# Kernel optimization log

Hardware: AMD Instinct MI355X
Metric: run time of the kernel (lower is better)

Reference implementation:

```python
import jax, jax.numpy as jnp
from jax import lax

D_MODEL = 1024
BATCH = 4
SEQ = 8192
DEPTH = 2

N_HEADS = 16
HEAD_DIM = D_MODEL // N_HEADS
HD = N_HEADS * HEAD_DIM
ROT_DIM = HEAD_DIM // 4
ROPE_THETA = 500000.0
Q_BLOCK = 128
N_KV_GROUPS = 2
HEADS_PER_GROUP = N_HEADS // N_KV_GROUPS
CMP_LEN = 32
CMP_STRIDE = 16
CMP_HIDDEN = 256
SLC_LEN = 64
SLC_TOPK = 16
WIN = 512
D_FF = 2816
CONV_W = 3
N_A_LAYERS = (DEPTH + 1) // 2
N_B_LAYERS = DEPTH // 2
RMS_EPS = 1e-6
NEG = -1e30
FORCED_SCORE = 1e6
FORGET_BIAS = 3.0


def rms_norm(x, g):
    xf = x.astype(jnp.float32)
    y = xf * lax.rsqrt(jnp.mean(xf * xf, axis=-1, keepdims=True) + RMS_EPS)
    return (y * g.astype(jnp.float32)).astype(x.dtype)


def partial_rope(x, pos):
    half = ROT_DIM // 2
    inv = ROPE_THETA ** (-jnp.arange(half, dtype=jnp.float32) * (2.0 / ROT_DIM))
    ang = pos.astype(jnp.float32)[..., None] * inv
    cos = jnp.cos(ang)[..., None, :]
    sin = jnp.sin(ang)[..., None, :]
    xf = x.astype(jnp.float32)
    x1 = xf[..., :half]
    x2 = xf[..., half:ROT_DIM]
    out = jnp.concatenate([x1 * cos - x2 * sin, x2 * cos + x1 * sin, xf[..., ROT_DIM:]], axis=-1)
    return out.astype(x.dtype)


def forgetting_attention(xn, w_in, b_f, q_gain, k_gain, w_out):
    B, T, _ = xn.shape
    proj = xn @ w_in
    q = rms_norm(proj[..., :HD].reshape(B, T, N_HEADS, HEAD_DIM), q_gain)
    k = rms_norm(proj[..., HD:2 * HD].reshape(B, T, N_HEADS, HEAD_DIM), k_gain)
    v = proj[..., 2 * HD:3 * HD].reshape(B, T, N_HEADS, HEAD_DIM)
    log_f = jax.nn.log_sigmoid((proj[..., 3 * HD:] + b_f).astype(jnp.float32))
    c = jnp.cumsum(log_f, axis=1).transpose(0, 2, 1)
    q = q.transpose(0, 2, 1, 3)
    k = k.transpose(0, 2, 1, 3)
    v = v.transpose(0, 2, 1, 3)
    scale = HEAD_DIM ** -0.5
    kpos = jnp.arange(T)

    def block(i):
        q0 = i * Q_BLOCK
        qb = lax.dynamic_slice_in_dim(q, q0, Q_BLOCK, axis=2)
        cb = lax.dynamic_slice_in_dim(c, q0, Q_BLOCK, axis=2)
        s = jnp.einsum('bhqd,bhkd->bhqk', qb, k, preferred_element_type=jnp.float32) * scale
        s = s + cb[..., :, None] - c[..., None, :]
        qpos = q0 + jnp.arange(Q_BLOCK)
        s = jnp.where(kpos[None, :] <= qpos[:, None], s, -jnp.inf)
        p = jax.nn.softmax(s, axis=-1)
        return jnp.einsum('bhqk,bhkd->bqhd', p.astype(v.dtype), v)

    o = lax.map(block, jnp.arange(T // Q_BLOCK))
    o = jnp.moveaxis(o, 0, 1).reshape(B, T, HD)
    return o @ w_out


def conv_ffn(xn, w_up, conv_w, conv_b, w_down):
    T = xn.shape[1]
    u = xn @ w_up
    u_pad = jnp.pad(u, ((0, 0), (CONV_W - 1, 0), (0, 0)))
    c = sum((conv_w[j] * u_pad[:, j:j + T] for j in range(CONV_W)), conv_b)
    gate, val = jnp.split(c, 2, axis=-1)
    return (jax.nn.silu(gate) * val) @ w_down


def shared_kv(h, positions, kv_norm, kv_w, kc_pe, vc_pe, kc_w1, kc_w2, vc_w1, vc_w2, kc_gain, ks_gain, kw_gain):
    B, T, _ = h.shape
    hn = rms_norm(h, kv_norm)
    parts = (hn @ kv_w).reshape(B, T, 6, N_KV_GROUPS, HEAD_DIM)
    kc_raw, vc_raw = parts[:, :, 0], parts[:, :, 1]
    ks, vs = parts[:, :, 2], parts[:, :, 3]
    kw, vw = parts[:, :, 4], parts[:, :, 5]
    n_cmp = (T - CMP_LEN) // CMP_STRIDE + 1
    starts = jnp.arange(n_cmp) * CMP_STRIDE
    idx = starts[:, None] + jnp.arange(CMP_LEN)[None, :]

    def compress(raw, pe, w1, w2):
        blk = raw[:, idx] + pe[None, None, :, None, :]
        blk = jnp.moveaxis(blk, 3, 2).reshape(B, n_cmp, N_KV_GROUPS, CMP_LEN * HEAD_DIM)
        return jax.nn.gelu(blk @ w1) @ w2

    kc = compress(kc_raw, kc_pe, kc_w1, kc_w2)
    vc = compress(vc_raw, vc_pe, vc_w1, vc_w2)
    ends = starts + CMP_LEN - 1
    kc = partial_rope(rms_norm(kc, kc_gain), positions[:, ends])
    ks = partial_rope(rms_norm(ks, ks_gain), positions)
    kw = partial_rope(rms_norm(kw, kw_gain), positions)
    return kc, vc, ks, vs, kw, vw


def native_sparse_attention(xn, positions, kc, vc, ks, vs, kw, vw, w_in, b_gate, q_gain, w_out):
    B, T, _ = xn.shape
    G, HG, dh = N_KV_GROUPS, HEADS_PER_GROUP, HEAD_DIM
    proj = xn @ w_in
    q = partial_rope(rms_norm(proj[..., :HD].reshape(B, T, N_HEADS, dh), q_gain), positions)
    q = q.reshape(B, T, G, HG, dh).transpose(0, 2, 3, 1, 4)
    gates = jax.nn.sigmoid((proj[..., HD:] + b_gate).astype(jnp.float32)).reshape(B, T, 3, G, HG)
    n_cmp = kc.shape[1]
    n_slc = T // SLC_LEN
    top_k = min(SLC_TOPK, n_slc)
    kc_g = kc.transpose(0, 2, 1, 3)
    vc_g = vc.transpose(0, 2, 1, 3)
    ks_blk = ks.transpose(0, 2, 1, 3).reshape(B, G, n_slc, SLC_LEN * dh)
    vs_blk = vs.transpose(0, 2, 1, 3).reshape(B, G, n_slc, SLC_LEN * dh)
    pad = ((0, 0), (0, 0), (WIN, 0), (0, 0))
    kw_pad = jnp.pad(kw.transpose(0, 2, 1, 3), pad)
    vw_pad = jnp.pad(vw.transpose(0, 2, 1, 3), pad)
    cmp_start = jnp.arange(n_cmp) * CMP_STRIDE
    cmp_end = cmp_start + CMP_LEN - 1
    slc_start = jnp.arange(n_slc) * SLC_LEN
    overlap = jnp.maximum(jnp.minimum(cmp_start[:, None] + CMP_LEN, slc_start[None, :] + SLC_LEN)
                          - jnp.maximum(cmp_start[:, None], slc_start[None, :]), 0).astype(jnp.float32) / CMP_LEN
    scale = dh ** -0.5
    bidx = jnp.arange(B)[:, None, None]
    gidx = jnp.arange(G)[None, :, None]
    jb = jnp.arange(n_slc)

    def block(i):
        q0 = i * Q_BLOCK
        qpos = q0 + jnp.arange(Q_BLOCK)
        qb = lax.dynamic_slice_in_dim(q, q0, Q_BLOCK, axis=3)
        s_c = jnp.einsum('bghqd,bgkd->bghqk', qb, kc_g, preferred_element_type=jnp.float32) * scale
        m_c = cmp_end[None, :] <= qpos[:, None]
        s_c = jnp.where(m_c, s_c, NEG)
        e_c = jnp.exp(s_c - jnp.max(s_c, axis=-1, keepdims=True)) * m_c
        p_c = e_c / jnp.maximum(jnp.sum(e_c, axis=-1, keepdims=True), 1.0)
        o_c = jnp.einsum('bghqk,bgkd->bqghd', p_c.astype(vc_g.dtype), vc_g)
        imp = jnp.einsum('bghqk,kn->bgqn', p_c, overlap)
        cur = qpos // SLC_LEN
        forced = (jb[None, :] == 0) | (jb[None, :] == cur[:, None]) | (jb[None, :] == cur[:, None] - 1)
        eligible = slc_start[None, :] <= qpos[:, None]
        score = jnp.where(eligible, jnp.where(forced, FORCED_SCORE, imp), NEG)
        _, sel = lax.top_k(score, top_k)
        flat = sel.reshape(B, G, Q_BLOCK * top_k)
        k_sel = ks_blk[bidx, gidx, flat].reshape(B, G, Q_BLOCK, top_k * SLC_LEN, dh)
        v_sel = vs_blk[bidx, gidx, flat].reshape(B, G, Q_BLOCK, top_k * SLC_LEN, dh)
        tok = (sel[..., None] * SLC_LEN + jnp.arange(SLC_LEN)).reshape(B, G, Q_BLOCK, top_k * SLC_LEN)
        m_s = tok <= qpos[None, None, :, None]
        s_s = jnp.einsum('bghqd,bgqkd->bghqk', qb, k_sel, preferred_element_type=jnp.float32) * scale
        p_s = jax.nn.softmax(jnp.where(m_s[:, :, None], s_s, -jnp.inf), axis=-1)
        o_s = jnp.einsum('bghqk,bgqkd->bqghd', p_s.astype(v_sel.dtype), v_sel)
        k_win = lax.dynamic_slice_in_dim(kw_pad, q0, WIN + Q_BLOCK, axis=2)
        v_win = lax.dynamic_slice_in_dim(vw_pad, q0, WIN + Q_BLOCK, axis=2)
        kpos = q0 - WIN + jnp.arange(WIN + Q_BLOCK)
        dist = qpos[:, None] - kpos[None, :]
        m_w = (dist >= 0) & (dist < WIN) & (kpos[None, :] >= 0)
        s_w = jnp.einsum('bghqd,bgkd->bghqk', qb, k_win, preferred_element_type=jnp.float32) * scale
        p_w = jax.nn.softmax(jnp.where(m_w, s_w, -jnp.inf), axis=-1)
        o_w = jnp.einsum('bghqk,bgkd->bqghd', p_w.astype(v_win.dtype), v_win)
        g = lax.dynamic_slice_in_dim(gates, q0, Q_BLOCK, axis=1)[..., None]
        o = g[:, :, 0] * o_c + g[:, :, 1] * o_s + g[:, :, 2] * o_w
        return o.astype(xn.dtype)

    o = lax.map(block, jnp.arange(T // Q_BLOCK))
    o = jnp.moveaxis(o, 0, 1).reshape(B, T, HD)
    return o @ w_out


def setup_inputs(seed: int = 0) -> dict:
    key = jax.random.key(seed)
    ks = jax.random.split(key, 32)
    f32 = jnp.float32
    nrm = lambda k, shape, s: jax.random.normal(k, shape, f32) * s
    gain = lambda k, shape: 1.0 + 0.02 * jax.random.normal(k, shape, f32)
    D, F, G = D_MODEL, D_FF, N_KV_GROUPS
    return {
        "x": jax.random.normal(ks[0], (BATCH, SEQ, D), f32),
        "positions": jnp.broadcast_to(jnp.arange(SEQ, dtype=jnp.int32), (BATCH, SEQ)),
        "a_norm": gain(ks[1], (N_A_LAYERS, D)),
        "a_w_in": nrm(ks[2], (N_A_LAYERS, D, 3 * HD + N_HEADS), D ** -0.5),
        "a_b_f": FORGET_BIAS + 0.1 * jax.random.normal(ks[3], (N_A_LAYERS, N_HEADS), f32),
        "a_q_gain": gain(ks[4], (N_A_LAYERS, HEAD_DIM)),
        "a_k_gain": gain(ks[5], (N_A_LAYERS, HEAD_DIM)),
        "a_w_out": nrm(ks[6], (N_A_LAYERS, HD, D), HD ** -0.5),
        "kv_norm": gain(ks[7], (D,)),
        "kv_w": nrm(ks[8], (D, 6 * G * HEAD_DIM), D ** -0.5),
        "kc_pe": nrm(ks[9], (CMP_LEN, HEAD_DIM), 0.02),
        "vc_pe": nrm(ks[10], (CMP_LEN, HEAD_DIM), 0.02),
        "kc_w1": nrm(ks[11], (CMP_LEN * HEAD_DIM, CMP_HIDDEN), (CMP_LEN * HEAD_DIM) ** -0.5),
        "kc_w2": nrm(ks[12], (CMP_HIDDEN, HEAD_DIM), CMP_HIDDEN ** -0.5),
        "vc_w1": nrm(ks[13], (CMP_LEN * HEAD_DIM, CMP_HIDDEN), (CMP_LEN * HEAD_DIM) ** -0.5),
        "vc_w2": nrm(ks[14], (CMP_HIDDEN, HEAD_DIM), CMP_HIDDEN ** -0.5),
        "kc_gain": gain(ks[15], (HEAD_DIM,)),
        "ks_gain": gain(ks[16], (HEAD_DIM,)),
        "kw_gain": gain(ks[17], (HEAD_DIM,)),
        "b_norm": gain(ks[18], (N_B_LAYERS, D)),
        "b_w_in": nrm(ks[19], (N_B_LAYERS, D, HD + 3 * N_HEADS), D ** -0.5),
        "b_b_gate": nrm(ks[20], (N_B_LAYERS, 3 * N_HEADS), 0.01),
        "b_q_gain": gain(ks[21], (N_B_LAYERS, HEAD_DIM)),
        "b_w_out": nrm(ks[22], (N_B_LAYERS, HD, D), HD ** -0.5),
        "f_norm": gain(ks[23], (DEPTH, D)),
        "f_w_up": nrm(ks[24], (DEPTH, D, 2 * F), D ** -0.5),
        "f_conv_w": nrm(ks[25], (DEPTH, CONV_W, 2 * F), CONV_W ** -0.5),
        "f_conv_b": nrm(ks[26], (DEPTH, 2 * F), 0.01),
        "f_w_down": nrm(ks[27], (DEPTH, F, D), F ** -0.5),
    }


def reference(x, positions, a_norm, a_w_in, a_b_f, a_q_gain, a_k_gain, a_w_out, kv_norm, kv_w, kc_pe, vc_pe, kc_w1, kc_w2, vc_w1, vc_w2, kc_gain, ks_gain, kw_gain, b_norm, b_w_in, b_b_gate, b_q_gain, b_w_out, f_norm, f_w_up, f_conv_w, f_conv_b, f_w_down):
    h = x
    kv = None
    for layer in range(DEPTH):
        if layer < N_A_LAYERS:
            i = layer
            h = h + forgetting_attention(rms_norm(h, a_norm[i]), a_w_in[i], a_b_f[i], a_q_gain[i], a_k_gain[i], a_w_out[i])
# ... rest of the reference not shown
```

## Files before the change

### kernel.hip

```cpp
#include <hip/hip_runtime.h>
#include <hip/hip_cooperative_groups.h>
#include <stdint.h>
#include <cstdio>
namespace cg = cooperative_groups;

#ifndef N_LAUNCH_SPLIT
#define N_LAUNCH_SPLIT 0
#endif

#define DI __device__ __forceinline__
typedef unsigned short bf16_t;
typedef short bf16x8 __attribute__((ext_vector_type(8)));
typedef short bf16x4 __attribute__((ext_vector_type(4)));
typedef float f32x16 __attribute__((ext_vector_type(16)));
typedef float f32x4 __attribute__((ext_vector_type(4)));
typedef unsigned u32x4 __attribute__((ext_vector_type(4)));
typedef unsigned u32x2 __attribute__((ext_vector_type(2)));

constexpr int T_ = 8192;
constexpr int NTOK = 32768;
constexpr int FF = 2816;
constexpr int NPHASE = 14;
constexpr int SMEM_BYTES = 73728;

struct Params {
  const float* x; const int* pos;
  const float *a_norm, *a_w_in, *a_b_f, *a_q_gain, *a_k_gain, *a_w_out;
  const float *kv_norm, *kv_w, *kc_pe, *vc_pe, *kc_w1, *kc_w2, *vc_w1, *vc_w2, *kc_gain, *ks_gain, *kw_gain;
  const float *b_norm, *b_w_in, *b_b_gate, *b_q_gain, *b_w_out;
  const float *f_norm, *f_w_up, *f_conv_w, *f_conv_b, *f_w_down;
  float* out;
  bf16_t *w_ain, *w_aout, *w_kv, *w_kc1, *w_vc1, *w_kc2, *w_vc2, *w_bin, *w_bout, *w_up0, *w_up1, *w_dn0, *w_dn1;
  bf16_t* hb; float* part; float* lf; float* cc; bf16_t* ob;
  bf16_t *qb, *kb, *vT; bf16_t* act;
  bf16_t *rawc, *ksb, *vsT, *kwb, *vwT, *qn; float* gates; bf16_t *hid, *kcb, *vcT; float* hidp;
};

typedef __bf16 bf16v2 __attribute__((ext_vector_type(2)));
typedef float f32x2 __attribute__((ext_vector_type(2)));
struct KArgs { const void* in[29]; float* out; char* ws; };
DI void fill_params(Params& p, const KArgs& ka) {
  p.x = (const float*)ka.in[0]; p.pos = (const int*)ka.in[1];
  p.a_norm = (const float*)ka.in[2]; p.a_w_in = (const float*)ka.in[3]; p.a_b_f = (const float*)ka.in[4]; p.a_q_gain = (const float*)ka.in[5];
  p.a_k_gain = (const float*)ka.in[6]; p.a_w_out = (const float*)ka.in[7]; p.kv_norm = (const float*)ka.in[8]; p.kv_w = (const float*)ka.in[9];
  p.kc_pe = (const float*)ka.in[10]; p.vc_pe = (const float*)ka.in[11]; p.kc_w1 = (const float*)ka.in[12]; p.kc_w2 = (const float*)ka.in[13];
  p.vc_w1 = (const float*)ka.in[14]; p.vc_w2 = (const float*)ka.in[15]; p.kc_gain = (const float*)ka.in[16]; p.ks_gain = (const float*)ka.in[17];
  p.kw_gain = (const float*)ka.in[18]; p.b_norm = (const float*)ka.in[19]; p.b_w_in = (const float*)ka.in[20]; p.b_b_gate = (const float*)ka.in[21];
  p.b_q_gain = (const float*)ka.in[22]; p.b_w_out = (const float*)ka.in[23]; p.f_norm = (const float*)ka.in[24]; p.f_w_up = (const float*)ka.in[25];
  p.f_conv_w = (const float*)ka.in[26]; p.f_conv_b = (const float*)ka.in[27]; p.f_w_down = (const float*)ka.in[28];
  p.out = ka.out;
  char* wsq = ka.ws;
#define TAKE(bytes) (wsq += (((size_t)(bytes)) + 255) & ~(size_t)255, wsq - ((((size_t)(bytes)) + 255) & ~(size_t)255))
  p.w_ain = (bf16_t*)TAKE((size_t)3200 * 1024 * 2); p.w_aout = (bf16_t*)TAKE((size_t)1024 * 1024 * 2); p.w_kv = (bf16_t*)TAKE((size_t)768 * 1024 * 2);
  p.w_kc1 = (bf16_t*)TAKE((size_t)256 * 2048 * 2); p.w_vc1 = (bf16_t*)TAKE((size_t)256 * 2048 * 2);
  p.w_kc2 = (bf16_t*)TAKE((size_t)128 * 256 * 2); p.w_vc2 = (bf16_t*)TAKE((size_t)128 * 256 * 2);
  p.w_bin = (bf16_t*)TAKE((size_t)1152 * 1024 * 2); p.w_bout = (bf16_t*)TAKE((size_t)1024 * 1024 * 2);
  p.w_up0 = (bf16_t*)TAKE((size_t)5632 * 1024 * 2); p.w_up1 = (bf16_t*)TAKE((size_t)5632 * 1024 * 2);
  p.w_dn0 = (bf16_t*)TAKE((size_t)1024 * FF * 2); p.w_dn1 = (bf16_t*)TAKE((size_t)1024 * FF * 2);
  p.hb = (bf16_t*)TAKE((size_t)NTOK * 1024 * 2); p.part = (float*)TAKE((size_t)NTOK * 16 * 4);
  p.lf = (float*)TAKE((size_t)64 * T_ * 4); p.cc = (float*)TAKE((size_t)64 * T_ * 4);
  p.ob = (bf16_t*)TAKE((size_t)NTOK * 1024 * 2);
  char* R = TAKE((size_t)NTOK * 1024 * 2 * 3);
#undef TAKE
  p.qb = (bf16_t*)R; p.kb = p.qb + (size_t)NTOK * 1024; p.vT = p.kb + (size_t)NTOK * 1024;
  p.act = (bf16_t*)R;
  {
    char* q = R;
    p.qn = (bf16_t*)q; q += (size_t)NTOK * 1024 * 2;
    p.rawc = (bf16_t*)q; q += (size_t)2 * 8 * T_ * 64 * 2;
    p.ksb = (bf16_t*)q; q += (size_t)8 * T_ * 64 * 2;
    p.vsT = (bf16_t*)q; q += (size_t)8 * T_ * 64 * 2;
    p.kwb = (bf16_t*)q; q += (size_t)8 * T_ * 64 * 2;
    p.vwT = (bf16_t*)q; q += (size_t)8 * T_ * 64 * 2;
    p.gates = (float*)q; q += (size_t)NTOK * 48 * 4;
    p.hid = (bf16_t*)q; q += (size_t)2 * 4096 * 256 * 2;
    p.kcb = (bf16_t*)q; q += (size_t)8 * 512 * 64 * 2;
    p.vcT = (bf16_t*)q; q += (size_t)8 * 64 * 512 * 2;
    p.hidp = (float*)q; q += (size_t)2 * 4 * 4096 * 256 * 4;
  }
}

DI bf16_t f2bf(float x) { return __builtin_bit_cast(bf16_t, (__bf16)x); }
DI unsigned pack2(float a, float b) { f32x2 v = {a, b}; return __builtin_bit_cast(unsigned, __builtin_convertvector(v, bf16v2)); }
DI float bf2f(bf16_t v) { return __uint_as_float(((unsigned)v) << 16); }
DI int crow(int i, int h) { return (i & 3) + 8 * (i >> 2) + 4 * h; }
DI f32x16 mfma32(bf16x8 a, bf16x8 b, f32x16 c) { return __builtin_amdgcn_mfma_f32_32x32x16_bf16(a, b, c, 0, 0, 0); }
DI f32x4 mfma16(bf16x8 a, bf16x8 b, f32x4 c) { return __builtin_amdgcn_mfma_f32_16x16x32_bf16(a, b, c, 0, 0, 0); }
DI float row_rstd(const float* part, int row) {
  const f32x4* q = (const f32x4*)(part + (size_t)row * 16);
  f32x4 a = q[0], b = q[1], c = q[2], d = q[3];
  float s = ((a.x + a.y) + (a.z + a.w)) + ((b.x + b.y) + (b.z + b.w)) + ((c.x + c.y) + (c.z + c.w)) + ((d.x + d.y) + (d.z + d.w));
  return rsqrtf(s * (1.0f / 1024.0f) + 1e-6f);
}
DI size_t a_off(int row, int k, int KB) { return (((size_t)((row >> 7) * KB + (k >> 6))) << 13) + ((row & 127) << 6) + (k & 63); }
DI void store_bf4(bf16_t* dst, float a, float b, float c, float d) { u32x2 v; v.x = pack2(a, b); v.y = pack2(c, d); *(u32x2*)dst = v; }

struct WJob { const float* src; bf16_t* dst; const float* gain; int K, Nsrc, Ndst, mode; };
DI WJob get_job(const Params& p, int j) {
  WJob w; w.gain = nullptr; w.mode = 0;
  switch (j) {
    case 0: w.src = p.a_w_in; w.dst = p.w_ain; w.gain = p.a_norm; w.K = 1024; w.Nsrc = 3088; w.Ndst = 3200; break;
    case 1: w.src = p.a_w_out; w.dst = p.w_aout; w.K = 1024; w.Nsrc = 1024; w.Ndst = 1024; break;
    case 2: w.src = p.kv_w; w.dst = p.w_kv; w.gain = p.kv_norm; w.K = 1024; w.Nsrc = 768; w.Ndst = 768; break;
    case 3: w.src = p.kc_w1; w.dst = p.w_kc1; w.K = 2048; w.Nsrc = 256; w.Ndst = 256; break;
    case 4: w.src = p.vc_w1; w.dst = p.w_vc1; w.K = 2048; w.Nsrc = 256; w.Ndst = 256; break;
    case 5: w.src = p.kc_w2; w.dst = p.w_kc2; w.K = 256; w.Nsrc = 64; w.Ndst = 128; break;
    case 6: w.src = p.vc_w2; w.dst = p.w_vc2; w.K = 256; w.Nsrc = 64; w.Ndst = 128; break;
    case 7: w.src = p.b_w_in; w.dst = p.w_bin; w.gain = p.b_norm; w.K = 1024; w.Nsrc = 1072; w.Ndst = 1152; break;
    case 8: w.src = p.b_w_out; w.dst = p.w_bout; w.K = 1024; w.Nsrc = 1024; w.Ndst = 1024; break;
    case 9: w.src = p.f_w_up; w.dst = p.w_up0; w.gain = p.f_norm; w.K = 1024; w.Nsrc = 5632; w.Ndst = 5632; w.mode = 1; break;
    case 10: w.src = p.f_w_up + (size_t)1024 * 5632; w.dst = p.w_up1; w.gain = p.f_norm + 1024; w.K = 1024; w.Nsrc = 5632; w.Ndst = 5632; w.mode = 1; break;
    case 11: w.src = p.f_w_down; w.dst = p.w_dn0; w.K = 2816; w.Nsrc = 1024; w.Ndst = 1024; break;
    default: w.src = p.f_w_down + (size_t)2816 * 1024; w.dst = p.w_dn1; w.K = 2816; w.Nsrc = 1024; w.Ndst = 1024; break;
  }
  return w;
}

DI void prep_load(const WJob& w, int t, int nkt, int tid, f32x4 (&v)[4], int& k0, int& n0d) {
  const int kt = t % nkt, nt = t / nkt;
  k0 = kt << 6; n0d = nt << 6;
  int sbase = n0d;
  if (w.mode == 1) { const int tile = n0d >> 7, half = (n0d >> 6) & 1; sbase = half * FF + tile * 64; }
#pragma unroll
  for (int i = 0; i < 4; ++i) {
    const int kk = (tid >> 4) + 16 * i, col = sbase + (tid & 15) * 4;
    v[i] = (f32x4){0.f, 0.f, 0.f, 0.f};
    if (col < w.Nsrc) v[i] = *(const f32x4*)(w.src + (size_t)(k0 + kk) * w.Nsrc + col);
    const float g = w.gain ? w.gain[k0 + kk] : 1.0f;
    v[i] *= g;
  }
}
DI void prep_lds(float* sT, const f32x4 (&v)[4], int tid) {
#pragma unroll
  for (int i = 0; i < 4; ++i) {
    const int kk = (tid >> 4) + 16 * i, nn = (tid & 15) * 4;
// ... 479 lines not shown
DI void flash_step(f32x16 (&o)[2], float& l, const bf16x8 (&qf)[4], const bf16_t* sK, const bf16_t* sV, const float* sC,
                   int kbase, int tq, float bias0, float inv_l, float* sImpRow, int lane, bool selok = true) {
  const int r = lane & 31, h = lane >> 5;
  constexpr float SC = 0.125f * 1.4426950408889634f;
  const int base_hi = (MODE == 2 || MODE == 3) ? ((tq - 31) >> 4) : tq;
#pragma unroll
  for (int sub = 0; sub < 2; ++sub) {
    f32x16 s;
#pragma unroll
    for (int i = 0; i < 16; ++i) s[i] = 0.f;
#pragma unroll
    for (int ks = 0; ks < 4; ++ks) {
      const bf16x8 a = *(const bf16x8*)(sK + (32 * sub + r) * 72 + 16 * ks + 8 * h);
      s = mfma32(a, qf[ks], s);
    }
    int hi = base_hi - kbase - 32 * sub - 4 * h;
    if (MODE == 4 && !selok) hi = -1;
    const int lo = (MODE == 1) ? hi - 511 : -1000000;
    const bool nomask = __all((hi >= 27) && (lo <= 0));
    if (MODE == 0) {
#pragma unroll
      for (int q = 0; q < 4; ++q) {
        const f32x4 c4 = *(const f32x4*)(sC + 32 * sub + 8 * q + 4 * h);
#pragma unroll
        for (int j = 0; j < 4; ++j) s[4 * q + j] = fmaf(s[4 * q + j], SC, bias0 - c4[j]);
      }
    } else {
#pragma unroll
      for (int i = 0; i < 16; ++i) s[i] = fmaf(s[i], SC, bias0);
    }
    if (!nomask) {
#pragma unroll
      for (int i = 0; i < 16; ++i) { const int cst = (i & 3) + 8 * (i >> 2); s[i] = (cst <= hi && cst >= lo) ? s[i] : -1e30f; }
    }
    float ls = 0.f;
#pragma unroll
    for (int i = 0; i < 16; ++i) { const float pv = __builtin_amdgcn_exp2f(s[i]); s[i] = pv; ls += pv; }
    l += ls;
    if (MODE == 2) continue;
    if (MODE == 3) {
#pragma unroll
      for (int q = 0; q < 4; ++q) {
        const float p3 = s[4 * q + 3] * inv_l;
        float A = (s[4 * q] + s[4 * q + 1] + s[4 * q + 2]) * inv_l + 0.5f * p3, B = 0.5f * p3;
        A += __shfl_xor(A, 1); A += __shfl_xor(A, 2); A += __shfl_xor(A, 4);
        B += __shfl_xor(B, 1); B += __shfl_xor(B, 2); B += __shfl_xor(B, 4);
        if ((r & 7) == 0) { const int j = ((kbase + 32 * sub) >> 2) + 2 * q + h; atomicAdd(&sImpRow[j], A); atomicAdd(&sImpRow[j + 1], B); }
      }
    }
#pragma unroll
    for (int st = 0; st < 2; ++st) {
      u32x4 pk;
      pk.x = pack2(s[8 * st + 0], s[8 * st + 1]); pk.y = pack2(s[8 * st + 2], s[8 * st + 3]);
      pk.z = pack2(s[8 * st + 4], s[8 * st + 5]); pk.w = pack2(s[8 * st + 6], s[8 * st + 7]);
      const bf16x8 pf = __builtin_bit_cast(bf16x8, pk);
#pragma unroll
      for (int d = 0; d < 2; ++d) {
        const bf16_t* vp = sV + (32 * d + r) * 72 + 32 * sub + 16 * st + 4 * h;
        const bf16x4 lo4 = *(const bf16x4*)vp, hi4 = *(const bf16x4*)(vp + 8);
        const bf16x8 vf = __builtin_shufflevector(lo4, hi4, 0, 1, 2, 3, 4, 5, 6, 7);
        o[d] = mfma32(vf, pf, o[d]);
      }
    }
  }
}

DI void tile_load(u32x4 (&kr)[2], u32x4 (&vr)[2], const bf16_t* kptr, int kstride, const bf16_t* vptr, int vstride, bool withV, int tid) {
#pragma unroll
  for (int i = 0; i < 2; ++i) {
    const int c = tid + 256 * i, row = c >> 3, ch = (c & 7) * 8;
    kr[i] = *(const u32x4*)(kptr + (size_t)row * kstride + ch);
    if (withV) vr[i] = *(const u32x4*)(vptr + (size_t)row * vstride + ch);
  }
}
DI void tile_store(const u32x4 (&kr)[2], const u32x4 (&vr)[2], bf16_t* sK, bf16_t* sV, bool withV, int tid) {
#pragma unroll
  for (int i = 0; i < 2; ++i) {
    const int c = tid + 256 * i, row = c >> 3, ch = (c & 7) * 8;
    *(u32x4*)(sK + row * 72 + ch) = kr[i];
    if (withV) *(u32x4*)(sV + row * 72 + ch) = vr[i];
  }
}

DI void phase_fox(const Params& p, char* smem) {
  bf16_t* sK = (bf16_t*)smem; bf16_t* sV = sK + 64 * 72; float* sC = (float*)(sV + 64 * 72);
  const int tid = threadIdx.x, lane = tid & 63, w = tid >> 6, r = lane & 31, h = lane >> 5;
  float gq = 0.f, gk = 0.f;
  for (int i = 0; i < 64; ++i) { gq = fmaxf(gq, fabsf(p.a_q_gain[i])); gk = fmaxf(gk, fabsf(p.a_k_gain[i])); }
  const float smax = 8.0f * gq * gk * 1.05f;
  const float thr = 40.0f + 2.0f * smax;
  const float negM2 = -smax * 1.4426950408889634f;
  for (int item = blockIdx.x; item < 4096; item += gridDim.x) {
    const int bh = item & 63, qt = 63 - (item >> 6), b = bh >> 4, head = bh & 15, t0 = qt * 128;
    const int tq = t0 + 32 * w + r;
    const bf16_t* qrow = p.qb + ((size_t)bh * T_ + tq) * 64;
    bf16x8 qf[4];
#pragma unroll
    for (int ks = 0; ks < 4; ++ks) qf[ks] = *(const bf16x8*)(qrow + 16 * ks + 8 * h);
    const float* cseq = p.cc + (size_t)bh * T_;
    const float cq = cseq[tq] * 1.4426950408889634f, c0 = cseq[t0];
    const bf16_t* kbp = p.kb + (size_t)bh * T_ * 64;
    const bf16_t* vbp = p.vT + (size_t)bh * 128 * 4096;
    f32x16 o[2];
#pragma unroll
    for (int d = 0; d < 2; ++d)
#pragma unroll
      for (int i = 0; i < 16; ++i) o[d][i] = 0.f;
    float l = 0.f;
    u32x4 kr[2], vr[2]; f32x4 cr = (f32x4){0.f, 0.f, 0.f, 0.f};
    int jt = 2 * qt + 1;
    tile_load(kr, vr, kbp + (size_t)jt * 4096, 64, vbp + (size_t)jt * 4096, 64, true, tid);
    if (tid < 16) cr = *(const f32x4*)(cseq + 64 * jt + 4 * tid);
    for (; jt >= 0; --jt) {
      const int kbase = 64 * jt;
      if (c0 - cseq[kbase + 63] < -thr) break;
      __syncthreads();
      tile_store(kr, vr, sK, sV, true, tid);
      if (tid < 16) *(f32x4*)(sC + 4 * tid) = cr * 1.4426950408889634f;
      __syncthreads();
      if (jt > 0) {
        tile_load(kr, vr, kbp + (size_t)(jt - 1) * 4096, 64, vbp + (size_t)(jt - 1) * 4096, 64, true, tid);
        if (tid < 16) cr = *(const f32x4*)(cseq + 64 * (jt - 1) + 4 * tid);
      }
      if (kbase <= t0 + 32 * w + 31) flash_step<0>(o, l, qf, sK, sV, sC, kbase, tq, cq + negM2, 0.f, nullptr, lane);
    }
    const float lt = l + __shfl_xor(l, 32);
    const float inv = 1.0f / lt;
    bf16_t* orow = p.ob + a_off(b * T_ + tq, head * 64, 16);
#pragma unroll
    for (int d = 0; d < 2; ++d)
#pragma unroll
      for (int q = 0; q < 4; ++q) store_bf4(orow + 32 * d + 8 * q + 4 * h, o[d][4 * q] * inv, o[d][4 * q + 1] * inv, o[d][4 * q + 2] * inv, o[d][4 * q + 3] * inv);
  }
}

DI void phase_nsa(const Params& p, char* smem) {
  bf16_t* sK = (bf16_t*)smem; bf16_t* sV = sK + 64 * 72;
  float* sImp = (float*)(sV + 64 * 72);
  float* sO = sImp + 16 * 132;
  unsigned* sMask = (unsigned*)(sO + 128 * 65);
  int* sList = (int*)(sMask + 64);
  const int tid = threadIdx.x, lane = tid & 63, w = tid >> 6, r = lane & 31, h = lane >> 5;
  float gqm = 0.f, gkm = 0.f;
  for (int i = 0; i < 64; ++i) { gqm = fmaxf(gqm, fabsf(p.b_q_gain[i])); gkm = fmaxf(gkm, fmaxf(fabsf(p.kc_gain[i]), fmaxf(fabsf(p.ks_gain[i]), fabsf(p.kw_gain[i])))); }
  const float negM2 = -8.0f * gqm * gkm * 1.05f * 1.4426950408889634f;
  for (int item = blockIdx.x; item < 4096; item += gridDim.x) {
    const int bg = item & 7, tt = 511 - (item >> 3), b = bg >> 1, g = bg & 1, t0 = tt * 16;
    const int tokl = 4 * w + (r >> 3), head = r & 7, tq = t0 + tokl;
    __syncthreads();
    for (int i = tid; i < 16 * 132; i += 256) sImp[i] = 0.f;
    bf16x8 qf[4];
    {
      const bf16_t* qrow = p.qn + ((size_t)b * T_ + tq) * 1024 + (g * 8 + head) * 64;
#pragma unroll
      for (int ks = 0; ks < 4; ++ks) qf[ks] = *(const bf16x8*)(qrow + 16 * ks + 8 * h);
    }
    const float* grow = p.gates + ((size_t)b * T_ + tq) * 48 + g * 8 + head;
    const float gate_c = grow[0], gate_w = grow[32];
    f32x16 o[2];
    float l = 0.f;
    u32x4 kr[2], vr[2];
    const int ncmp = t0 >> 4, nct = (ncmp + 63) >> 6;
    const bf16_t* kcp = p.kcb + (size_t)bg * 512 * 64;
    const bf16_t* vcp = p.vcT + (size_t)bg * 8 * 4096;
    if (nct > 0) tile_load(kr, vr, kcp, 64, vcp, 64, false, tid);
    for (int jt = 0; jt < nct; ++jt) {
      __syncthreads();
      tile_store(kr, vr, sK, sV, false, tid);
      __syncthreads();
      if (jt + 1 < nct) tile_load(kr, vr, kcp + (size_t)(jt + 1) * 4096, 64, vcp, 64, false, tid);
      flash_step<2>(o, l, qf, sK, sV, nullptr, 64 * jt, tq, negM2, 0.f, nullptr, lane);
    }
    const float lc = l + __shfl_xor(l, 32);
    const float inv_lc = lc > 0.f ? 1.0f / lc : 0.f;
#pragma unroll
    for (int d = 0; d < 2; ++d)
#pragma unroll
      for (int i = 0; i < 16; ++i) o[d][i] = 0.f;
    float l2 = 0.f;
    if (nct > 0) tile_load(kr, vr, kcp, 64, vcp, 64, true, tid);
    for (int jt = 0; jt < nct; ++jt) {
      __syncthreads();
      tile_store(kr, vr, sK, sV, true, tid);
      __syncthreads();
      if (jt + 1 < nct) tile_load(kr, vr, kcp + (size_t)(jt + 1) * 4096, 64, vcp + (size_t)(jt + 1) * 4096, 64, true, tid);
      flash_step<3>(o, l2, qf, sK, sV, nullptr, 64 * jt, tq, negM2, inv_lc, sImp + tokl * 132, lane);
    }
    {
      const float sc = gate_c * inv_lc;
      float* orow = sO + (32 * w + r) * 65;
#pragma unroll
      for (int d = 0; d < 2; ++d)
#pragma unroll
        for (int i = 0; i < 16; ++i) orow[32 * d + crow(i, h)] = o[d][i] * sc;
    }
    __syncthreads();
    const int cur = t0 >> 6;
    for (int tk = 0; tk < 4; ++tk) {
      const int tok = 4 * w + tk;
      float* sc = sImp + tok * 132;
      for (int j = lane; j <= cur; j += 64) if (j == 0 || j == cur || j == cur - 1) sc[j] = 1e6f;
    }
    __syncthreads();
    for (int tk = 0; tk < 4; ++tk) {
      const int tok = 4 * w + tk;
      const float* sc = sImp + tok * 132;
      unsigned long long mk0, mk1;
      {
        const int j = lane;
        const bool vj = j <= cur;
        const float sj = vj ? sc[j] : 0.f;
        int rank = 0;
        for (int i = 0; i <= cur; ++i) { const float si = sc[i]; rank += ((si > sj) || (si == sj && i < j)) ? 1 : 0; }
        mk0 = __ballot(vj && rank < 16);
      }
      {
        const int j = lane + 64;
        const bool vj = j <= cur;
        const float sj = vj ? sc[j] : 0.f;
        int rank = 0;
        for (int i = 0; i <= cur; ++i) { const float si = sc[i]; rank += ((si > sj) || (si == sj && i < j)) ? 1 : 0; }
        mk1 = __ballot(vj && rank < 16);
      }
      if (lane == 0) {
        sMask[tok * 4 + 0] = (unsigned)mk0; sMask[tok * 4 + 1] = (unsigned)(mk0 >> 32);
        sMask[tok * 4 + 2] = (unsigned)mk1; sMask[tok * 4 + 3] = (unsigned)(mk1 >> 32);
      }
    }
    __syncthreads();
    int n_un;
    {
      unsigned u0 = 0, u1 = 0, u2 = 0, u3 = 0;
      for (int tok = 0; tok < 16; ++tok) { u0 |= sMask[tok * 4]; u1 |= sMask[tok * 4 + 1]; u2 |= sMask[tok * 4 + 2]; u3 |= sMask[tok * 4 + 3]; }
      const int c0 = __popc(u0), c1 = __popc(u1), c2 = __popc(u2), c3 = __popc(u3);
      n_un = c0 + c1 + c2 + c3;
      if (tid < 128) {
        const int wd = tid >> 5, bit = tid & 31;
        const unsigned uw = wd == 0 ? u0 : wd == 1 ? u1 : wd == 2 ? u2 : u3;
        if ((uw >> bit) & 1u) {
          const int pre = (wd > 0 ? c0 : 0) + (wd > 1 ? c1 : 0) + (wd > 2 ? c2 : 0);
          sList[pre + __popc(uw & ((1u << bit) - 1u))] = tid;
        }
      }
    }
    __syncthreads();
#pragma unroll
    for (int d = 0; d < 2; ++d)
#pragma unroll
      for (int i = 0; i < 16; ++i) o[d][i] = 0.f;
    l = 0.f;
    {
      const bf16_t* ksp = p.ksb + (size_t)bg * T_ * 64;
      const bf16_t* vsp = p.vsT + (size_t)bg * 128 * 4096;
      {
        const int blk = sList[0];
        tile_load(kr, vr, ksp + (size_t)blk * 4096, 64, vsp + (size_t)blk * 4096, 64, true, tid);
      }
      for (int e = 0; e < n_un; ++e) {
        const int blk = sList[e];
        __syncthreads();
        tile_store(kr, vr, sK, sV, true, tid);
        __syncthreads();
        if (e + 1 < n_un) {
          const int nb = sList[e + 1];
          tile_load(kr, vr, ksp + (size_t)nb * 4096, 64, vsp + (size_t)nb * 4096, 64, true, tid);
        }
        const int wd = blk >> 5, bit = blk & 31;
        const unsigned wm = sMask[(4 * w) * 4 + wd] | sMask[(4 * w + 1) * 4 + wd] | sMask[(4 * w + 2) * 4 + wd] | sMask[(4 * w + 3) * 4 + wd];
        if ((wm >> bit) & 1u) {
          const bool selok = (sMask[tokl * 4 + wd] >> bit) & 1u;
          flash_step<4>(o, l, qf, sK, sV, nullptr, 64 * blk, tq, negM2, 0.f, nullptr, lane, selok);
        }
      }
      const float lt = l + __shfl_xor(l, 32);
      const float sc = grow[16] / lt;
      float* orow = sO + (32 * w + r) * 65;
#pragma unroll
      for (int d = 0; d < 2; ++d)
#pragma unroll
        for (int i = 0; i < 16; ++i) orow[32 * d + crow(i, h)] += o[d][i] * sc;
    }
#pragma unroll
    for (int d = 0; d < 2; ++d)
#pragma unroll
      for (int i = 0; i < 16; ++i) o[d][i] = 0.f;
    l = 0.f;
    {
      const int klo = t0 - 511 > 0 ? t0 - 511 : 0, jt0 = klo >> 6, jt1 = (t0 + 15) >> 6;
      const bf16_t* kwp = p.kwb + (size_t)bg * T_ * 64;
      const bf16_t* vwp = p.vwT + (size_t)bg * 128 * 4096;
      tile_load(kr, vr, kwp + (size_t)jt0 * 4096, 64, vwp + (size_t)jt0 * 4096, 64, true, tid);
      for (int jt = jt0; jt <= jt1; ++jt) {
        __syncthreads();
        tile_store(kr, vr, sK, sV, true, tid);
        __syncthreads();
        if (jt < jt1) tile_load(kr, vr, kwp + (size_t)(jt + 1) * 4096, 64, vwp + (size_t)(jt + 1) * 4096, 64, true, tid);
        flash_step<1>(o, l, qf, sK, sV, nullptr, 64 * jt, tq, negM2, 0.f, nullptr, lane);
      }
      const float lt = l + __shfl_xor(l, 32);
      const float sc = gate_w / lt;
      float* orow = sO + (32 * w + r) * 65;
#pragma unroll
      for (int d = 0; d < 2; ++d)
#pragma unroll
        for (int i = 0; i < 16; ++i) orow[32 * d + crow(i, h)] += o[d][i] * sc;
    }
    __syncthreads();
    for (int c = tid; c < 128 * 16; c += 256) {
      const int row = c >> 4, d4 = (c & 15) * 4, tok = row >> 3, hd = row & 7;
      const float* s = sO + row * 65 + d4;
      store_bf4(p.ob + a_off(b * T_ + t0 + tok, (g * 8 + hd) * 64 + d4, 16), s[0], s[1], s[2], s[3]);
    }
  }
}

#ifdef ONLY_PHASE
#define PH_ON(n) ((n) == ONLY_PHASE)
#else
#define PH_ON(n) true
#endif
#define REP_PHASE -1
#define PHASE(n, ...) \
  if (PH_ON(n) && ph_lo <= (n) && (n) < ph_hi) { __VA_ARGS__ } \
  if ((n) == REP_PHASE) { cg::this_grid().sync(); { __VA_ARGS__ } } \
  if (ph_lo <= (n) && (n) + 1 < ph_hi) cg::this_grid().sync();

__global__ void __launch_bounds__(256, 2) yoco_megakernel(KArgs ka, int ph_lo, int ph_hi) {
  __shared__ __attribute__((aligned(16))) char smem[SMEM_BYTES];
  Params p;
  fill_params(p, ka);
  PHASE(0, phase_prep(p, smem);)
  PHASE(1, { ALPlain al{p.hb, 16}; EpiFoxIn ep{p}; gemm_phase(al, p.w_ain, 1024, 256, 25, ep, smem); })
  PHASE(2, phase_scan(p, smem);)
  PHASE(3, phase_fox(p, smem);)
  PHASE(4, { ALPlain al{p.ob, 16}; EpiResid ep{p.x, p.out, p.hb, p.part}; gemm_phase(al, p.w_aout, 1024, 256, 8, ep, smem); })
  PHASE(5, { ALFfn al{p.hb}; EpiFfnUp ep{p.part, p.f_conv_w, p.f_conv_b, p.act}; gemm_phase(al, p.w_up0, 1024, 264, 44, ep, smem); })
  PHASE(6, { ALPlain al{p.act, 44}; EpiResid ep{p.out, p.out, p.hb, p.part}; gemm_phase(al, p.w_dn0, FF, 256, 8, ep, smem); })
  PHASE(7, {
    ALPlain al{p.hb, 16};
    { EpiKv ep{p}; gemm_phase(al, p.w_kv, 1024, 256, 6, ep, smem); }
    { EpiBIn ep{p}; gemm_phase(al, p.w_bin, 1024, 256, 9, ep, smem); }
  })
  PHASE(8, {
    for (int item = blockIdx.x; item < 512; item += gridDim.x) {
      const int sel = item & 1, ks4 = (item >> 1) & 3, nt = (item >> 3) & 1, mt = item >> 4;
      ALCmp1 al{p.rawc + (size_t)sel * 8 * T_ * 64, sel ? p.vc_pe : p.kc_pe};
      EpiCmp1P ep{p.hidp + (size_t)(sel * 4 + ks4) * 4096 * 256};
      gemm_tile(al, sel ? p.w_vc1 : p.w_kc1, 2048, mt, nt, ep, smem, ks4 * 8, 8);
    }
  })
  PHASE(9, {
    for (int item = blockIdx.x; item < 64; item += gridDim.x) {
      const int sel = item & 1, mt = item >> 1;
      ALCmp2P al{p.hidp + (size_t)sel * 4 * 4096 * 256};
      EpiCmp2 ep{p, sel};
      gemm_tile(al, sel ? p.w_vc2 : p.w_kc2, 256, mt, 0, ep, smem);
    }
  })
  PHASE(10, phase_nsa(p, smem);)
  PHASE(11, { ALPlain al{p.ob, 16}; EpiResid ep{p.out, p.out, p.hb, p.part}; gemm_phase(al, p.w_bout, 1024, 256, 8, ep, smem); })
  PHASE(12, { ALFfn al{p.hb}; EpiFfnUp ep{p.part, p.f_conv_w + 3 * 5632, p.f_conv_b + 5632, p.act}; gemm_phase(al, p.w_up1, 1024, 264, 44, ep, smem); })
  PHASE(13, { ALPlain al{p.act, 44}; EpiResid ep{p.out, p.out, p.hb, p.part}; gemm_phase(al, p.w_dn1, FF, 256, 8, ep, smem); })
}

extern "C" void kernel_launch(void* const* d_in, const int* in_sizes, int n_in, void* d_out, int out_size, void* d_ws, size_t ws_size, hipStream_t stream) {
  KArgs p{};
  for (int i = 0; i < 29; ++i) p.in[i] = d_in[i];
  p.out = (float*)d_out; p.ws = (char*)d_ws;
  static int grid_blocks = 0;
  if (!grid_blocks) {
    int dev = 0, cus = 0, per_cu = 0;
    hipGetDevice(&dev);
    hipDeviceGetAttribute(&cus, hipDeviceAttributeMultiprocessorCount, dev);
    hipOccupancyMaxActiveBlocksPerMultiprocessor(&per_cu, yoco_megakernel, 256, 0);
    if (per_cu > 2) per_cu = 2;
    if (per_cu < 1) per_cu = 1;
    grid_blocks = cus * per_cu;
    grid_blocks &= ~7;
  }
#if N_LAUNCH_SPLIT
  for (int ph = 0; ph < NPHASE; ++ph) {
    int lo = ph, hi = ph + 1;
    hipLaunchKernelGGL(yoco_megakernel, dim3(grid_blocks), dim3(256), 0, stream, p, lo, hi);
  }
#else
  int lo = 0, hi = NPHASE;
  void* args[] = {&p, &lo, &hi};
  hipError_t e = hipLaunchCooperativeKernel((void*)yoco_megakernel, dim3(grid_blocks), dim3(256), args, 0, stream);
  if (e != hipSuccess) fprintf(stderr, "cooperative launch failed: %s (grid %d)\n", hipGetErrorString(e), grid_blocks);
#endif
}
```

Baseline: 4.986 ms.

## Replace grid syncs with hierarchical XCD barrier and double-buffer attention KV tiles

Adds a custom two-level grid barrier that first counts blocks per XCD, then syncs XCD leaders through global atomics. It replaces the cooperative-groups grid sync between most phases and relies on a workspace region zeroed with a memset on every launch. Separately, the FoX and NSA attention loops are restructured into a shared double-buffered loop so each tile needs one __syncthreads instead of two. The NSA shared-memory scratch regions are overlapped to make room for the second buffer. The custom barrier adds timeout and spin logic, and it is risky if the hardware-register XCC id read or the per-XCD counts are wrong.

```diff
diff --git a/kernel.hip b/kernel.hip
--- a/kernel.hip
+++ b/kernel.hip
@@ -33,7 +33,7 @@
   bf16_t *w_ain, *w_aout, *w_kv, *w_kc1, *w_vc1, *w_kc2, *w_vc2, *w_bin, *w_bout, *w_up0, *w_up1, *w_dn0, *w_dn1;
   bf16_t* hb; float* part; float* lf; float* cc; bf16_t* ob;
   bf16_t *qb, *kb, *vT; bf16_t* act;
-  bf16_t *rawc, *ksb, *vsT, *kwb, *vwT, *qn; float* gates; bf16_t *hid, *kcb, *vcT; float* hidp;
+  bf16_t *rawc, *ksb, *vsT, *kwb, *vwT, *qn; float* gates; bf16_t *hid, *kcb, *vcT; float* hidp; unsigned* bar;
 };
 
 typedef __bf16 bf16v2 __attribute__((ext_vector_type(2)));
@@ -51,6 +51,7 @@
   p.out = ka.out;
   char* wsq = ka.ws;
 #define TAKE(bytes) (wsq += (((size_t)(bytes)) + 255) & ~(size_t)255, wsq - ((((size_t)(bytes)) + 255) & ~(size_t)255))
+  p.bar = (unsigned*)TAKE(16384);
   p.w_ain = (bf16_t*)TAKE((size_t)3200 * 1024 * 2); p.w_aout = (bf16_t*)TAKE((size_t)1024 * 1024 * 2); p.w_kv = (bf16_t*)TAKE((size_t)768 * 1024 * 2);
   p.w_kc1 = (bf16_t*)TAKE((size_t)256 * 2048 * 2); p.w_vc1 = (bf16_t*)TAKE((size_t)256 * 2048 * 2);
   p.w_kc2 = (bf16_t*)TAKE((size_t)128 * 256 * 2); p.w_vc2 = (bf16_t*)TAKE((size_t)128 * 256 * 2);
@@ -696,8 +697,24 @@
   }
 }
 
+template <class LoadF, class StoreF, class BodyF>
+DI void dense_loop(int n, LoadF ld, StoreF st, BodyF body) {
+  if (n <= 0) return;
+  ld(0); st(0);
+  if (n > 1) ld(1);
+  __syncthreads();
+  for (int e = 0; e < n; ++e) {
+    const int cur = e & 1;
+    if (e + 1 < n) st(cur ^ 1);
+    if (e + 2 < n) ld(e + 2);
+    body(e, cur);
+    __syncthreads();
+  }
+}
+
 DI void phase_fox(const Params& p, char* smem) {
-  bf16_t* sK = (bf16_t*)smem; bf16_t* sV = sK + 64 * 72; float* sC = (float*)(sV + 64 * 72);
+  bf16_t* sKV = (bf16_t*)smem;
+  float* sC = (float*)(sKV + 4 * 64 * 72);
   const int tid = threadIdx.x, lane = tid & 63, w = tid >> 6, r = lane & 31, h = lane >> 5;
   float gq = 0.f, gk = 0.f;
   for (int i = 0; i < 64; ++i) { gq = fmaxf(gq, fabsf(p.a_q_gain[i])); gk = fmaxf(gk, fabsf(p.a_k_gain[i])); }
@@ -722,22 +739,16 @@
       for (int i = 0; i < 16; ++i) o[d][i] = 0.f;
     float l = 0.f;
     u32x4 kr[2], vr[2]; f32x4 cr = (f32x4){0.f, 0.f, 0.f, 0.f};
-    int jt = 2 * qt + 1;
-    tile_load(kr, vr, kbp + (size_t)jt * 4096, 64, vbp + (size_t)jt * 4096, 64, true, tid);
-    if (tid < 16) cr = *(const f32x4*)(cseq + 64 * jt + 4 * tid);
-    for (; jt >= 0; --jt) {
-      const int kbase = 64 * jt;
-      if (c0 - cseq[kbase + 63] < -thr) break;
-      __syncthreads();
-      tile_store(kr, vr, sK, sV, true, tid);
-      if (tid < 16) *(f32x4*)(sC + 4 * tid) = cr * 1.4426950408889634f;
-      __syncthreads();
-      if (jt > 0) {
-        tile_load(kr, vr, kbp + (size_t)(jt - 1) * 4096, 64, vbp + (size_t)(jt - 1) * 4096, 64, true, tid);
-        if (tid < 16) cr = *(const f32x4*)(cseq + 64 * (jt - 1) + 4 * tid);
-      }
-      if (kbase <= t0 + 32 * w + 31) flash_step<0>(o, l, qf, sK, sV, sC, kbase, tq, cq + negM2, 0.f, nullptr, lane);
-    }
+    const int jmax = 2 * qt + 1;
+    int jmin = jmax;
+    while (jmin > 0 && !(c0 - cseq[64 * (jmin - 1) + 63] < -thr)) --jmin;
+    dense_loop(jmax - jmin + 1,
+      [&](int e) { const int jt = jmax - e; tile_load(kr, vr, kbp + (size_t)jt * 4096, 64, vbp + (size_t)jt * 4096, 64, true, tid); if (tid < 16) cr = *(const f32x4*)(cseq + 64 * jt + 4 * tid); },
+      [&](int bf) { tile_store(kr, vr, sKV + bf * 2 * 64 * 72, sKV + bf * 2 * 64 * 72 + 64 * 72, true, tid); if (tid < 16) *(f32x4*)(sC + bf * 64 + 4 * tid) = cr * 1.4426950408889634f; },
+      [&](int e, int cur) {
+        const int kbase = 64 * (jmax - e);
+        if (kbase <= t0 + 32 * w + 31) flash_step<0>(o, l, qf, sKV + cur * 2 * 64 * 72, sKV + cur * 2 * 64 * 72 + 64 * 72, sC + cur * 64, kbase, tq, cq + negM2, 0.f, nullptr, lane);
+      });
     const float lt = l + __shfl_xor(l, 32);
     const float inv = 1.0f / lt;
     bf16_t* orow = p.ob + a_off(b * T_ + tq, head * 64, 16);
@@ -749,15 +760,16 @@
 }
 
 DI void phase_nsa(const Params& p, char* smem) {
-  bf16_t* sK = (bf16_t*)smem; bf16_t* sV = sK + 64 * 72;
-  float* sImp = (float*)(sV + 64 * 72);
-  float* sO = sImp + 16 * 132;
-  unsigned* sMask = (unsigned*)(sO + 128 * 65);
+  bf16_t* sKV = (bf16_t*)smem;
+  float* sU = (float*)(sKV + 4 * 64 * 72);
+  float* sImp = sU; float* sO = sU;
+  unsigned* sMask = (unsigned*)(sU + 128 * 65);
   int* sList = (int*)(sMask + 64);
   const int tid = threadIdx.x, lane = tid & 63, w = tid >> 6, r = lane & 31, h = lane >> 5;
   float gqm = 0.f, gkm = 0.f;
   for (int i = 0; i < 64; ++i) { gqm = fmaxf(gqm, fabsf(p.b_q_gain[i])); gkm = fmaxf(gkm, fmaxf(fabsf(p.kc_gain[i]), fmaxf(fabsf(p.ks_gain[i]), fabsf(p.kw_gain[i])))); }
   const float negM2 = -8.0f * gqm * gkm * 1.05f * 1.4426950408889634f;
+  auto stK = [&](int bf) { return sKV + bf * 2 * 64 * 72; };
   for (int item = blockIdx.x; item < 4096; item += gridDim.x) {
     const int bg = item & 7, tt = 511 - (item >> 3), b = bg >> 1, g = bg & 1, t0 = tt * 16;
     const int tokl = 4 * w + (r >> 3), head = r & 7, tq = t0 + tokl;
@@ -777,14 +789,10 @@
     const int ncmp = t0 >> 4, nct = (ncmp + 63) >> 6;
     const bf16_t* kcp = p.kcb + (size_t)bg * 512 * 64;
     const bf16_t* vcp = p.vcT + (size_t)bg * 8 * 4096;
-    if (nct > 0) tile_load(kr, vr, kcp, 64, vcp, 64, false, tid);
-    for (int jt = 0; jt < nct; ++jt) {
-      __syncthreads();
-      tile_store(kr, vr, sK, sV, false, tid);
-      __syncthreads();
-      if (jt + 1 < nct) tile_load(kr, vr, kcp + (size_t)(jt + 1) * 4096, 64, vcp, 64, false, tid);
-      flash_step<2>(o, l, qf, sK, sV, nullptr, 64 * jt, tq, negM2, 0.f, nullptr, lane);
-    }
+    dense_loop(nct,
+      [&](int e) { tile_load(kr, vr, kcp + (size_t)e * 4096, 64, vcp, 64, false, tid); },
+      [&](int bf) { tile_store(kr, vr, stK(bf), stK(bf) + 64 * 72, false, tid); },
+      [&](int e, int cur) { flash_step<2>(o, l, qf, stK(cur), stK(cur) + 64 * 72, nullptr, 64 * e, tq, negM2, 0.f, nullptr, lane); });
     const float lc = l + __shfl_xor(l, 32);
     const float inv_lc = lc > 0.f ? 1.0f / lc : 0.f;
 #pragma unroll
@@ -792,28 +800,16 @@
 #pragma unroll
       for (int i = 0; i < 16; ++i) o[d][i] = 0.f;
     float l2 = 0.f;
-    if (nct > 0) tile_load(kr, vr, kcp, 64, vcp, 64, true, tid);
-    for (int jt = 0; jt < nct; ++jt) {
-      __syncthreads();
-      tile_store(kr, vr, sK, sV, true, tid);
-      __syncthreads();
-      if (jt + 1 < nct) tile_load(kr, vr, kcp + (size_t)(jt + 1) * 4096, 64, vcp + (size_t)(jt + 1) * 4096, 64, true, tid);
-      flash_step<3>(o, l2, qf, sK, sV, nullptr, 64 * jt, tq, negM2, inv_lc, sImp + tokl * 132, lane);
-    }
-    {
-      const float sc = gate_c * inv_lc;
-      float* orow = sO + (32 * w + r) * 65;
-#pragma unroll
-      for (int d = 0; d < 2; ++d)
-#pragma unroll
-        for (int i = 0; i < 16; ++i) orow[32 * d + crow(i, h)] = o[d][i] * sc;
-    }
-    __syncthreads();
-    const int cur = t0 >> 6;
+    dense_loop(nct,
+      [&](int e) { tile_load(kr, vr, kcp + (size_t)e * 4096, 64, vcp + (size_t)e * 4096, 64, true, tid); },
+      [&](int bf) { tile_store(kr, vr, stK(bf), stK(bf) + 64 * 72, true, tid); },
+      [&](int e, int cur) { flash_step<3>(o, l2, qf, stK(cur), stK(cur) + 64 * 72, nullptr, 64 * e, tq, negM2, inv_lc, sImp + tokl * 132, lane); });
+    __syncthreads();
+    const int cur_blk = t0 >> 6;
     for (int tk = 0; tk < 4; ++tk) {
       const int tok = 4 * w + tk;
       float* sc = sImp + tok * 132;
-      for (int j = lane; j <= cur; j += 64) if (j == 0 || j == cur || j == cur - 1) sc[j] = 1e6f;
+      for (int j = lane; j <= cur_blk; j += 64) if (j == 0 || j == cur_blk || j == cur_blk - 1) sc[j] = 1e6f;
     }
     __syncthreads();
     for (int tk = 0; tk < 4; ++tk) {
@@ -822,18 +818,18 @@
       unsigned long long mk0, mk1;
       {
         const int j = lane;
-        const bool vj = j <= cur;
+        const bool vj = j <= cur_blk;
         const float sj = vj ? sc[j] : 0.f;
         int rank = 0;
-        for (int i = 0; i <= cur; ++i) { const float si = sc[i]; rank += ((si > sj) || (si == sj && i < j)) ? 1 : 0; }
+        for (int i = 0; i <= cur_blk; ++i) { const float si = sc[i]; rank += ((si > sj) || (si == sj && i < j)) ? 1 : 0; }
         mk0 = __ballot(vj && rank < 16);
       }
       {
         const int j = lane + 64;
-        const bool vj = j <= cur;
+        const bool vj = j <= cur_blk;
         const float sj = vj ? sc[j] : 0.f;
         int rank = 0;
-        for (int i = 0; i <= cur; ++i) { const float si = sc[i]; rank += ((si > sj) || (si == sj && i < j)) ? 1 : 0; }
+        for (int i = 0; i <= cur_blk; ++i) { const float si = sc[i]; rank += ((si > sj) || (si == sj && i < j)) ? 1 : 0; }
         mk1 = __ballot(vj && rank < 16);
       }
       if (lane == 0) {
@@ -858,6 +854,14 @@
       }
     }
     __syncthreads();
+    {
+      const float sc = gate_c * inv_lc;
+      float* orow = sO + (32 * w + r) * 65;
+#pragma unroll
+      for (int d = 0; d < 2; ++d)
+#pragma unroll
+        for (int i = 0; i < 16; ++i) orow[32 * d + crow(i, h)] = o[d][i] * sc;
+    }
 #pragma unroll
     for (int d = 0; d < 2; ++d)
 #pragma unroll
@@ -866,26 +870,18 @@
     {
       const bf16_t* ksp = p.ksb + (size_t)bg * T_ * 64;
       const bf16_t* vsp = p.vsT + (size_t)bg * 128 * 4096;
-      {
-        const int blk = sList[0];
-        tile_load(kr, vr, ksp + (size_t)blk * 4096, 64, vsp + (size_t)blk * 4096, 64, true, tid);
-      }
-      for (int e = 0; e < n_un; ++e) {
-        const int blk = sList[e];
-        __syncthreads();
-        tile_store(kr, vr, sK, sV, true, tid);
-        __syncthreads();
-        if (e + 1 < n_un) {
-          const int nb = sList[e + 1];
-          tile_load(kr, vr, ksp + (size_t)nb * 4096, 64, vsp + (size_t)nb * 4096, 64, true, tid);
-        }
-        const int wd = blk >> 5, bit = blk & 31;
-        const unsigned wm = sMask[(4 * w) * 4 + wd] | sMask[(4 * w + 1) * 4 + wd] | sMask[(4 * w + 2) * 4 + wd] | sMask[(4 * w + 3) * 4 + wd];
-        if ((wm >> bit) & 1u) {
-          const bool selok = (sMask[tokl * 4 + wd] >> bit) & 1u;
-          flash_step<4>(o, l, qf, sK, sV, nullptr, 64 * blk, tq, negM2, 0.f, nullptr, lane, selok);
-        }
-      }
+      dense_loop(n_un,
+        [&](int e) { const int blk = sList[e]; tile_load(kr, vr, ksp + (size_t)blk * 4096, 64, vsp + (size_t)blk * 4096, 64, true, tid); },
+        [&](int bf) { tile_store(kr, vr, stK(bf), stK(bf) + 64 * 72, true, tid); },
+        [&](int e, int cur) {
+          const int blk = sList[e];
+          const int wd = blk >> 5, bit = blk & 31;
+          const unsigned wm = sMask[(4 * w) * 4 + wd] | sMask[(4 * w + 1) * 4 + wd] | sMask[(4 * w + 2) * 4 + wd] | sMask[(4 * w + 3) * 4 + wd];
+          if ((wm >> bit) & 1u) {
+            const bool selok = (sMask[tokl * 4 + wd] >> bit) & 1u;
+            flash_step<4>(o, l, qf, stK(cur), stK(cur) + 64 * 72, nullptr, 64 * blk, tq, negM2, 0.f, nullptr, lane, selok);
+          }
+        });
       const float lt = l + __shfl_xor(l, 32);
       const float sc = grow[16] / lt;
       float* orow = sO + (32 * w + r) * 65;
@@ -903,14 +899,10 @@
       const int klo = t0 - 511 > 0 ? t0 - 511 : 0, jt0 = klo >> 6, jt1 = (t0 + 15) >> 6;
       const bf16_t* kwp = p.kwb + (size_t)bg * T_ * 64;
       const bf16_t* vwp = p.vwT + (size_t)bg * 128 * 4096;
-      tile_load(kr, vr, kwp + (size_t)jt0 * 4096, 64, vwp + (size_t)jt0 * 4096, 64, true, tid);
-      for (int jt = jt0; jt <= jt1; ++jt) {
-        __syncthreads();
-        tile_store(kr, vr, sK, sV, true, tid);
-        __syncthreads();
-        if (jt < jt1) tile_load(kr, vr, kwp + (size_t)(jt + 1) * 4096, 64, vwp + (size_t)(jt + 1) * 4096, 64, true, tid);
-        flash_step<1>(o, l, qf, sK, sV, nullptr, 64 * jt, tq, negM2, 0.f, nullptr, lane);
-      }
+      dense_loop(jt1 - jt0 + 1,
+        [&](int e) { tile_load(kr, vr, kwp + (size_t)(jt0 + e) * 4096, 64, vwp + (size_t)(jt0 + e) * 4096, 64, true, tid); },
+        [&](int bf) { tile_store(kr, vr, stK(bf), stK(bf) + 64 * 72, true, tid); },
+        [&](int e, int cur) { flash_step<1>(o, l, qf, stK(cur), stK(cur) + 64 * 72, nullptr, 64 * (jt0 + e), tq, negM2, 0.f, nullptr, lane); });
       const float lt = l + __shfl_xor(l, 32);
       const float sc = gate_w / lt;
       float* orow = sO + (32 * w + r) * 65;
@@ -926,6 +918,69 @@
       store_bf4(p.ob + a_off(b * T_ + t0 + tok, (g * 8 + hd) * 64 + d4, 16), s[0], s[1], s[2], s[3]);
     }
   }
+}
+
+
+#define XB_TMO      128
+#define XB_XCNT(j)  (256  + 64 * (j))
+#define XB_XSUB(j)  (1280 + 64 * (j))
+#define XB_XGEN(j)  (2304 + 64 * (j))
+#define XB_TOP      3328
+#define XB_TOPGEN   3392
+#define XCD_BAR_WORDS 3456
+#define XB_SPIN_CAP (1u << 18)
+#define LAS __attribute__((address_space(3)))
+DI unsigned xb_ld(unsigned* p) { return __hip_atomic_load(p, __ATOMIC_RELAXED, __HIP_MEMORY_SCOPE_AGENT); }
+DI unsigned xb_add(unsigned* p, unsigned v) { return __hip_atomic_fetch_add(p, v, __ATOMIC_RELAXED, __HIP_MEMORY_SCOPE_AGENT); }
+DI unsigned xb_xcc_id() { return (unsigned)__builtin_amdgcn_s_getreg((3 << 11) | 20) & 0xFu; }
+#define XB_SPIN(cond, bar) do { unsigned _sp = 0; while (cond) { __builtin_amdgcn_s_sleep(1); \
+    if ((++_sp & 255u) == 0u) { if (xb_ld(&(bar)[XB_TMO])) break; if (_sp > XB_SPIN_CAP) { atomicAdd(&(bar)[XB_TMO], 1u); break; } } } } while (0)
+struct XcdBarrier { unsigned* bar; unsigned x; volatile LAS unsigned* st; };
+DI XcdBarrier xcd_barrier_post(unsigned* bar, volatile LAS unsigned* st) {
+  XcdBarrier b; b.bar = bar; b.x = xb_xcc_id(); b.st = st;
+  if (threadIdx.x == 0) (void)xb_add(&bar[XB_XCNT(b.x)], 1u);
+  return b;
+}
+DI void xcd_barrier_complete(unsigned* bar, unsigned x, unsigned& nloc, unsigned& nx) {
+  const unsigned G = gridDim.x * gridDim.y * gridDim.z;
+  unsigned sum, cnt, mine, sp = 0u;
+  for (;;) {
+    sum = 0u; cnt = 0u; mine = 0u;
+#pragma unroll
+    for (unsigned j = 0; j < 16; ++j) { const unsigned c = xb_ld(&bar[XB_XCNT(j)]); sum += c; cnt += (c > 0u) ? 1u : 0u; mine = (j == x) ? c : mine; }
+    if (sum == G) break;
+    __builtin_amdgcn_s_sleep(1);
+    if ((++sp & 255u) == 0u) { if (xb_ld(&bar[XB_TMO])) break; if (sp > XB_SPIN_CAP) { atomicAdd(&bar[XB_TMO], 1u); break; } }
+  }
+  nloc = mine > 0u ? mine : 1u; nx = cnt > 0u ? cnt : 1u;
+}
+DI void xcd_barrier(const XcdBarrier& b) {
+  asm volatile("s_waitcnt vmcnt(0)" ::: "memory");
+  __syncthreads();
+  if (threadIdx.x == 0) {
+    unsigned* bar = b.bar;
+    __builtin_amdgcn_s_waitcnt(0);
+    unsigned nloc = b.st[0], nx = b.st[1];
+    if (nloc == 0u) { xcd_barrier_complete(bar, b.x, nloc, nx); b.st[0] = nloc; b.st[1] = nx; }
+    const unsigned old = xb_add(&bar[XB_XSUB(b.x)], 1u);
+    const unsigned gen = old / nloc;
+    if (old + 1u == (gen + 1u) * nloc) {
+      __builtin_amdgcn_fence(__ATOMIC_RELEASE, "agent");
+      asm volatile("s_waitcnt vmcnt(0)" ::: "memory");
+      const unsigned og = xb_add(&bar[XB_TOP], 1u);
+      const unsigned tg = og / nx;
+      if (og + 1u == (tg + 1u) * nx) xb_add(&bar[XB_TOPGEN], 1u);
+      else XB_SPIN(xb_ld(&bar[XB_TOPGEN]) == tg, bar);
+      __builtin_amdgcn_fence(__ATOMIC_ACQUIRE, "agent");
+      xb_add(&bar[XB_XGEN(b.x)], 1u);
+      asm volatile("s_waitcnt vmcnt(0)" ::: "memory");
+    } else {
+      XB_SPIN(xb_ld(&bar[XB_XGEN(b.x)]) == gen, bar);
+      __builtin_amdgcn_fence(__ATOMIC_ACQUIRE, "agent");
+      asm volatile("s_waitcnt vmcnt(0)" ::: "memory");
+    }
+  }
+  __syncthreads();
 }
 
 #ifdef ONLY_PHASE
@@ -937,12 +992,16 @@
 #define PHASE(n, ...) \
   if (PH_ON(n) && ph_lo <= (n) && (n) < ph_hi) { __VA_ARGS__ } \
   if ((n) == REP_PHASE) { cg::this_grid().sync(); { __VA_ARGS__ } } \
-  if (ph_lo <= (n) && (n) + 1 < ph_hi) cg::this_grid().sync();
+  if (ph_lo <= (n) && (n) + 1 < ph_hi) { if ((n) == 0) cg::this_grid().sync(); else xcd_barrier(xb); }
 
 __global__ void __launch_bounds__(256, 2) yoco_megakernel(KArgs ka, int ph_lo, int ph_hi) {
   __shared__ __attribute__((aligned(16))) char smem[SMEM_BYTES];
   Params p;
   fill_params(p, ka);
+  __shared__ __attribute__((aligned(16))) unsigned xb_words[4];
+  if (threadIdx.x < 4) xb_words[threadIdx.x] = 0u;
+  __syncthreads();
+  const XcdBarrier xb = xcd_barrier_post(p.bar, (volatile LAS unsigned*)xb_words);
   PHASE(0, phase_prep(p, smem);)
   PHASE(1, { ALPlain al{p.hb, 16}; EpiFoxIn ep{p}; gemm_phase(al, p.w_ain, 1024, 256, 25, ep, smem); })
   PHASE(2, phase_scan(p, smem);)
@@ -981,6 +1040,7 @@
   KArgs p{};
   for (int i = 0; i < 29; ++i) p.in[i] = d_in[i];
   p.out = (float*)d_out; p.ws = (char*)d_ws;
+  hipMemsetAsync(d_ws, 0, 16384, stream);
   static int grid_blocks = 0;
   if (!grid_blocks) {
     int dev = 0, cus = 0, per_cu = 0;
```

Result: faster. 4.615 ms (-7.5%).
